# Kernel tuning notes

Measured on AMD Instinct MI355X. Metric: run time of the kernel, lower is better.

## Reference

```python
"""Hybrid parallel-branch decoder layer (Griffin-style gated merge) with two causal token mixers.

Branch A: chunked gMLP spatial gating (causal lower-triangular 128x128 mixing per channel group).
Branch B: RetNet multi-scale retention in chunkwise-recurrent form (rotary q/k, per-head decay).
Each branch is widened Mamba-style with a SiLU gate path, projected to D_MODEL, merged by
per-channel sigmoid gates, then passed through one output projection, followed by a DeepNorm
post-LayerNorm residual update.

Inputs : x (BATCH, SEQ, D_MODEL) float32 plus per-layer parameters stacked over DEPTH.
Output : (BATCH, SEQ, D_MODEL) float32.
"""
import jax, jax.numpy as jnp
from jax import lax
import numpy as np

D_MODEL = 2048
BATCH = 4
SEQ = 4096
DEPTH = 1

CHUNK = 128
A_WIDTH = D_MODEL
A_GROUPS = 8
A_GROUP_DIM = A_WIDTH // A_GROUPS
R_HEADS = 8
R_QK_DIM = D_MODEL // (2 * R_HEADS)
R_V_DIM = D_MODEL // R_HEADS
R_QK_WIDTH = R_HEADS * R_QK_DIM
R_V_WIDTH = R_HEADS * R_V_DIM
ROPE_BASE = 10000.0
LN_EPS = 1e-5
DEEPNORM_ALPHA = (2 * DEPTH) ** 0.25
DEEPNORM_BETA = (8 * DEPTH) ** -0.25

IN_WIDTHS = (A_WIDTH, A_WIDTH, A_WIDTH,
             R_QK_WIDTH, R_QK_WIDTH, R_V_WIDTH, R_V_WIDTH,
             D_MODEL, D_MODEL)
IN_WIDTH = sum(IN_WIDTHS)
IN_SPLITS = tuple(int(s) for s in np.cumsum(IN_WIDTHS)[:-1])


def standardize(x):
    xf = x.astype(jnp.float32)
    mu = jnp.mean(xf, axis=-1, keepdims=True)
    var = jnp.mean(jnp.square(xf - mu), axis=-1, keepdims=True)
    return ((xf - mu) * lax.rsqrt(var + LN_EPS)).astype(x.dtype)


def layer_norm(x, g, b):
    return standardize(x) * g + b


def rotary(x, positions):
    d = x.shape[-1]
    freqs = ROPE_BASE ** (-jnp.arange(0, d, 2, dtype=jnp.float32) / d)
    ang = positions.astype(jnp.float32)[:, None] * freqs[None, :]
    cos = jnp.cos(ang).astype(x.dtype)[None, :, None, :]
    sin = jnp.sin(ang).astype(x.dtype)[None, :, None, :]
    x1, x2 = x[..., : d // 2], x[..., d // 2:]
    return jnp.concatenate([x1 * cos - x2 * sin, x1 * sin + x2 * cos], axis=-1)


def spatial_gating(u, v, ln_g, ln_b, w_s, b_s):
    bsz, s, _ = v.shape
    n = s // CHUNK
    v = layer_norm(v, ln_g, ln_b).reshape(bsz, n, CHUNK, A_GROUPS, A_GROUP_DIM)
    causal = jnp.tril(jnp.ones((CHUNK, CHUNK), dtype=w_s.dtype))
    ws = w_s * causal[None]
    sv = jnp.einsum('gts,bnsgc->bntgc', ws, v) + b_s.T[None, None, :, :, None]
    return u * sv.reshape(bsz, s, A_WIDTH)


def retention(q, k, v):
    bsz, s, h, dk = q.shape
    dv = v.shape[-1]
    n = s // CHUNK
    dt = q.dtype
    log_gamma = jnp.log1p(-jnp.exp2(-5.0 - jnp.arange(h, dtype=jnp.float32)))
    idx = jnp.arange(CHUNK, dtype=jnp.float32)
    q = q.reshape(bsz, n, CHUNK, h, dk)
    k = (k * (dk ** -0.5)).reshape(bsz, n, CHUNK, h, dk)
    v = v.reshape(bsz, n, CHUNK, h, dv)
    rel = idx[:, None] - idx[None, :]
    decay = jnp.where(rel[None] >= 0,
                      jnp.exp(log_gamma[:, None, None] * jnp.maximum(rel, 0.0)[None]), 0.0).astype(dt)
    scores = jnp.einsum('bnthd,bnshd->bnhts', q, k) * decay[None, None]
    inner = jnp.einsum('bnhts,bnshe->bnthe', scores, v)
    w_state = jnp.exp(log_gamma[None, :] * (CHUNK - 1 - idx)[:, None]).astype(dt)
    kv = jnp.einsum('bnshd,bnshe->bnhde', k * w_state[None, None, :, :, None], v)
    chunk_decay = jnp.exp(log_gamma * CHUNK).astype(kv.dtype)[None, :, None, None]

    def step(state, kv_i):
        return state * chunk_decay + kv_i, state

    init = jnp.zeros((bsz, h, dk, dv), dtype=kv.dtype)
    _, r_prev = lax.scan(step, init, jnp.moveaxis(kv, 1, 0))
    r_prev = jnp.moveaxis(r_prev, 0, 1)
    cross_decay = jnp.exp(log_gamma[None, :] * (idx + 1.0)[:, None]).astype(dt)
    cross = jnp.einsum('bnthd,bnhde->bnthe', q, r_prev) * cross_decay[None, None, :, :, None]
    out = standardize(inner + cross)
    return out.reshape(bsz, s, h * dv)


def setup_inputs(seed: int = 0) -> dict:
    key = jax.random.key(seed)
    ks = jax.random.split(key, 13)
    f32 = jnp.float32
    nrm = lambda k, shape: jax.random.normal(k, shape, dtype=f32)
    x = nrm(ks[0], (BATCH, SEQ, D_MODEL))
    w_in = nrm(ks[1], (DEPTH, D_MODEL, IN_WIDTH)) * D_MODEL ** -0.5
    b_gate = 0.01 * nrm(ks[2], (DEPTH, 2 * D_MODEL))
    ln_v_g = 1.0 + 0.02 * nrm(ks[3], (DEPTH, A_WIDTH))
    ln_v_b = 0.02 * nrm(ks[4], (DEPTH, A_WIDTH))
    w_s = nrm(ks[5], (DEPTH, A_GROUPS, CHUNK, CHUNK)) * CHUNK ** -0.5
    b_s = 1.0 + 0.02 * nrm(ks[6], (DEPTH, A_GROUPS, CHUNK))
    w_oa = nrm(ks[7], (DEPTH, A_WIDTH, D_MODEL)) * (A_WIDTH ** -0.5) * DEEPNORM_BETA
    w_ob = nrm(ks[8], (DEPTH, R_V_WIDTH, D_MODEL)) * (R_V_WIDTH ** -0.5) * DEEPNORM_BETA
    w_out = nrm(ks[9], (DEPTH, D_MODEL, D_MODEL)) * (D_MODEL ** -0.5) * DEEPNORM_BETA
    ln_g = 1.0 + 0.02 * nrm(ks[10], (DEPTH, D_MODEL))
    ln_b = 0.02 * nrm(ks[11], (DEPTH, D_MODEL))
    return {"x": x, "w_in": w_in, "b_gate": b_gate, "ln_v_g": ln_v_g, "ln_v_b": ln_v_b,
            "w_s": w_s, "b_s": b_s, "w_oa": w_oa, "w_ob": w_ob, "w_out": w_out,
            "ln_g": ln_g, "ln_b": ln_b}


def reference(x, w_in, b_gate, ln_v_g, ln_v_b, w_s, b_s, w_oa, w_ob, w_out, ln_g, ln_b):
    bsz, s, _ = x.shape
    positions = jnp.arange(s, dtype=jnp.int32)
    for l in range(DEPTH):
        h = x @ w_in[l]
        a_u, a_v, a_z, r_q, r_k, r_v, r_z, g_a, g_b = jnp.split(h, IN_SPLITS, axis=-1)
        ya = spatial_gating(jax.nn.gelu(a_u), jax.nn.gelu(a_v), ln_v_g[l], ln_v_b[l], w_s[l], b_s[l])
        ya = (ya * jax.nn.silu(a_z)) @ w_oa[l]
        q = rotary(r_q.reshape(bsz, s, R_HEADS, R_QK_DIM), positions)
        k = rotary(r_k.reshape(bsz, s, R_HEADS, R_QK_DIM), positions)
        ret = retention(q, k, r_v.reshape(bsz, s, R_HEADS, R_V_DIM))
        yb = (ret * jax.nn.silu(r_z)) @ w_ob[l]
        ga = jax.nn.sigmoid(g_a + b_gate[l, :D_MODEL])
        gb = jax.nn.sigmoid(g_b + b_gate[l, D_MODEL:])
        out = (ga * ya + gb * yb) @ w_out[l]
        x = layer_norm(DEEPNORM_ALPHA * x + out, ln_g[l], ln_b[l])
    return x
```

## Files before the change

kernel.hip:

```cpp
#include <hip/hip_runtime.h>
#include <hip/hip_cooperative_groups.h>
#include <cstdio>
#include <cstdint>
#include <cmath>
namespace cg = cooperative_groups;

#ifndef MK_N_LAUNCHES
#define MK_N_LAUNCHES 1
#endif

#ifndef MIX_GATE
#define MIX_GATE 1
#endif
#ifndef MIX_KV
#define MIX_KV 1
#endif
#ifndef MIX_RET
#define MIX_RET 1
#endif
#define LAS __attribute__((address_space(3)))
#define GAS __attribute__((address_space(1)))
typedef unsigned short bf16_t;
typedef short bf16x8 __attribute__((ext_vector_type(8)));
typedef float f32x4 __attribute__((ext_vector_type(4)));
typedef float f32x2 __attribute__((ext_vector_type(2)));
typedef unsigned u32x4 __attribute__((ext_vector_type(4)));
typedef unsigned u32x2 __attribute__((ext_vector_type(2)));

constexpr int M = 16384, D = 2048, NIN = 16384, SEQ = 4096, NCH = 32  , CH = 128;
constexpr int NHEAD = 8, DK = 128, DV = 256;
constexpr float LN_EPS = 1e-5f;
constexpr float DN_ALPHA = 1.189207115002721f;
constexpr float K_SCALE = 0.08838834764831845f;

constexpr size_t MiB = 1u << 20;
constexpr size_t WS_CTL = 0;
constexpr size_t WS_WOA = 1 * MiB, WS_WOB = 9 * MiB, WS_WOUT = 17 * MiB;
constexpr size_t WS_CS = 25 * MiB;
constexpr size_t WS_WSM = 27 * MiB;
constexpr size_t WS_C2 = 27 * MiB + 512 * 1024;
constexpr size_t WS_VSTAT = 28 * MiB;
constexpr size_t WS_XB = 32 * MiB, WS_WIN = 96 * MiB;
constexpr size_t WS_UZ = 160 * MiB, WS_VT = 224 * MiB, WS_Q = 288 * MiB, WS_K = 320 * MiB, WS_RVT = 352 * MiB, WS_RZ = 416 * MiB;
// ... 645 lines not shown
            for (int s = 0; s <= t; ++s) inner += bf2f(ps[t * RS + s]) * bf2f(ks[e * RS + s]);
            for (int d = 0; d < 128; ++d) cross += bf2f(qs[t * RS + d]) * bf2f(rs_[e * RS + d]);
            const float o = inner + cross * __builtin_amdgcn_exp2f(lg * (float)(t + 1));
            oscr[t * 256 + eh * 128 + e] = o;
            const float s1 = wave_sum(o), s2 = wave_sum(o * o);
            if (F.lane == 0) { atomicAdd((float*)&st[t * 2], s1); atomicAdd((float*)&st[t * 2 + 1], s2); }
        }
        __syncthreads();
    }
    for (int eh = 0; eh < 2; ++eh)
        for (int t = th; t < 128; t += 4) {
            const float mean = st[t * 2] * (1.0f / 256.0f); float var = st[t * 2 + 1] * (1.0f / 256.0f) - mean * mean; var = var > 0.f ? var : 0.f;
            const float rstd = 1.0f / sqrtf(var + LN_EPS);
            const float o = oscr[t * 256 + eh * 128 + e];
            bf16_t* p = rz + (size_t)(t0 + t) * D + h * 256 + eh * 128 + e;
            *p = (bf16_t)f2bf((o - mean) * rstd * bf2f(*p));
        }
}

#define MFMA16(X, Y, C) __builtin_amdgcn_mfma_f32_16x16x32_bf16((X), (Y), (C), 0, 0, 0)
__device__ __forceinline__ bf16x8 ldfrag(const bf16_t* p) { return *(const bf16x8*)p; }
__device__ __forceinline__ bf16x8 pack8(const float (&v)[8]) { u32x4 w; w.x = pk2(v[0], v[1]); w.y = pk2(v[2], v[3]); w.z = pk2(v[4], v[5]); w.w = pk2(v[6], v[7]); return __builtin_bit_cast(bf16x8, w); }
__device__ __forceinline__ void unpack8(bf16x8 f, float (&v)[8]) { const u32x4 w = __builtin_bit_cast(u32x4, f); v[0] = bflo(w.x); v[1] = bfhi(w.x); v[2] = bflo(w.y); v[3] = bfhi(w.y); v[4] = bflo(w.z); v[5] = bfhi(w.z); v[6] = bflo(w.w); v[7] = bfhi(w.w); }

__device__ __forceinline__ void gate_task(const Args& a, int task, int lane) {
    unsigned char* ws = a.ws;
    const int w = task & 7, unit = task >> 3, g = unit & 7, n = (unit >> 3) & 31, b = unit >> 8;
    const int fr = lane & 15, fq = lane >> 4;
    const int t0 = b * SEQ + n * CH, cw = g * 256 + w * 32;
    const bf16_t* vTb = (const bf16_t*)(ws + WS_VT) + ((size_t)(b * NCH + n) * 2048 + cw) * CH;
    const float* vstat = (const float*)(ws + WS_VSTAT) + (size_t)t0 * 2;
    const bf16_t* wsm = (const bf16_t*)(ws + WS_WSM) + (size_t)g * CH * CH;
    const float* c2t = (const float*)(ws + WS_C2) + g * CH; const float* bst = a.in[6] + g * CH;
    bf16_t* uz = (bf16_t*)(ws + WS_UZ);
    bf16x8 xf[2][4];
    const int xrow = 8 * (fr >> 2) + (fr & 3);
#pragma unroll
    for (int kk = 0; kk < 4; ++kk) {
        float mu[8], rs[8];
        const f32x4* sp = (const f32x4*)(vstat + (size_t)(32 * kk + 8 * fq) * 2);
#pragma unroll
        for (int h2 = 0; h2 < 4; ++h2) { const f32x4 v = sp[h2];
            { const float m = v[0] * (1.0f / 2048.0f); float var = v[1] * (1.0f / 2048.0f) - m * m; var = var > 0.f ? var : 0.f; mu[2 * h2] = m; rs[2 * h2] = 1.0f / sqrtf(var + LN_EPS); }
            { const float m = v[2] * (1.0f / 2048.0f); float var = v[3] * (1.0f / 2048.0f) - m * m; var = var > 0.f ? var : 0.f; mu[2 * h2 + 1] = m; rs[2 * h2 + 1] = 1.0f / sqrtf(var + LN_EPS); } }
#pragma unroll
        for (int aa = 0; aa < 2; ++aa) {
            float v[8]; unpack8(ldfrag(vTb + (size_t)(xrow + 4 * aa) * CH + 32 * kk + 8 * fq), v);
#pragma unroll
            for (int q = 0; q < 8; ++q) v[q] = (v[q] - mu[q]) * rs[q];
            xf[aa][kk] = pack8(v);
        }
    }
    float lg8[8], lb8[8];
    { const f32x4* gp = (const f32x4*)(a.in[3] + cw + 8 * fq); const f32x4* bp = (const f32x4*)(a.in[4] + cw + 8 * fq);
      const f32x4 g0 = gp[0], g1 = gp[1], b0 = bp[0], b1 = bp[1];
#pragma unroll
      for (int j = 0; j < 4; ++j) { lg8[j] = g0[j]; lg8[4 + j] = g1[j]; lb8[j] = b0[j]; lb8[4 + j] = b1[j]; } }
#pragma unroll
    for (int tt = 0; tt < 8; ++tt) {
        const int t = 16 * tt + fr;
        f32x4 acc0 = (f32x4){0.f, 0.f, 0.f, 0.f}, acc1 = (f32x4){0.f, 0.f, 0.f, 0.f};
#pragma unroll
        for (int kk = 0; kk < 4; ++kk) if (kk <= (tt >> 1)) {
            const bf16x8 yf = ldfrag(wsm + (size_t)t * CH + 32 * kk + 8 * fq);
            acc0 = MFMA16(xf[0][kk], yf, acc0); acc1 = MFMA16(xf[1][kk], yf, acc1);
        }
        const float c2 = c2t[t], bs = bst[t];
        bf16_t* up = uz + (size_t)(t0 + t) * D + cw + 8 * fq;
        float u8[8]; unpack8(*(const bf16x8*)up, u8);
#pragma unroll
        for (int r = 0; r < 4; ++r) { u8[r] *= lg8[r] * acc0[r] + lb8[r] * c2 + bs; u8[4 + r] *= lg8[4 + r] * acc1[r] + lb8[4 + r] * c2 + bs; }
        *(bf16x8*)up = pack8(u8);
    }
}

__device__ __forceinline__ void kv_task(const Args& a, int task, int lane) {
    unsigned char* ws = a.ws;
    const int w = task & 7, unit = task >> 3, n = unit & 31, h = (unit >> 5) & 7, b = unit >> 8;
    const int fr = lane & 15, fq = lane >> 4;
    const bf16_t* rvTb = (const bf16_t*)(ws + WS_RVT) + ((size_t)(b * NCH + n) * 2048 + h * 256 + 32 * w) * CH;
    const bf16_t* kTb = (const bf16_t*)(ws + WS_KT) + ((size_t)(b * NCH + n) * 1024 + h * 128) * CH;
    bf16_t* kvT = (bf16_t*)(ws + WS_KVT) + (size_t)((b * 8 + h) * NCH + n) * (256 * 128) + (size_t)(32 * w) * 128;
    const float lg = a.lg2[h];
    bf16x8 yf[2][4];
#pragma unroll
    for (int kk = 0; kk < 4; ++kk) {
        float wd[8];
#pragma unroll
        for (int q = 0; q < 8; ++q) wd[q] = __builtin_amdgcn_exp2f(lg * (float)(127 - (32 * kk + 8 * fq + q)));
#pragma unroll
        for (int et = 0; et < 2; ++et) { float v[8]; unpack8(ldfrag(rvTb + (size_t)(16 * et + fr) * CH + 32 * kk + 8 * fq), v);
#pragma unroll
            for (int q = 0; q < 8; ++q) v[q] *= wd[q];
            yf[et][kk] = pack8(v); }
    }
    const int xrow = 8 * (fr >> 2) + (fr & 3);
#pragma unroll
    for (int dp = 0; dp < 4; ++dp) {
        f32x4 acc[2][2];
#pragma unroll
        for (int aa = 0; aa < 2; ++aa)
#pragma unroll
            for (int et = 0; et < 2; ++et) acc[aa][et] = (f32x4){0.f, 0.f, 0.f, 0.f};
#pragma unroll
        for (int kk = 0; kk < 4; ++kk)
#pragma unroll
            for (int aa = 0; aa < 2; ++aa) {
                const bf16x8 xf = ldfrag(kTb + (size_t)(32 * dp + xrow + 4 * aa) * CH + 32 * kk + 8 * fq);
                acc[aa][0] = MFMA16(xf, yf[0][kk], acc[aa][0]); acc[aa][1] = MFMA16(xf, yf[1][kk], acc[aa][1]);
            }
#pragma unroll
        for (int et = 0; et < 2; ++et) {
            const float v[8] = {acc[0][et][0], acc[0][et][1], acc[0][et][2], acc[0][et][3], acc[1][et][0], acc[1][et][1], acc[1][et][2], acc[1][et][3]};
            *(bf16x8*)(kvT + (size_t)(16 * et + fr) * 128 + 32 * dp + 8 * fq) = pack8(v);
        }
    }
}

__device__ __forceinline__ void ret_task(const Args& a, int task, int lane, int wave, LAS unsigned char* lds) {
    unsigned char* ws = a.ws;
    const int w = task & 7, unit = task >> 3, n = unit & 31, h = (unit >> 5) & 7, b = unit >> 8;
    const int fr = lane & 15, fq = lane >> 4;
    const int t0 = b * SEQ + n * CH, tl = 16 * w + fr;
    const bf16_t* qg = (const bf16_t*)(ws + WS_Q) + (size_t)(t0 + tl) * 1024 + h * 128;
    const bf16_t* kg = (const bf16_t*)(ws + WS_K) + (size_t)t0 * 1024 + h * 128;
    const bf16_t* rvTb = (const bf16_t*)(ws + WS_RVT) + ((size_t)(b * NCH + n) * 2048 + h * 256) * CH;
    const bf16_t* RTb = (const bf16_t*)(ws + WS_RT) + (size_t)((b * 8 + h) * NCH + n) * (256 * 128);
    bf16_t* rzp = (bf16_t*)(ws + WS_RZ) + (size_t)(t0 + tl) * D + h * 256;
    const float lg = a.lg2[h];
    const int xrow = 8 * (fr >> 2) + (fr & 3);
    const int nsb = (w >> 1) + 1;
    bf16x8 qf[4];
#pragma unroll
    for (int kk = 0; kk < 4; ++kk) qf[kk] = ldfrag(qg + 32 * kk + 8 * fq);
    bf16x8 pf[4];
#pragma unroll
    for (int sb = 0; sb < 4; ++sb) {
        pf[sb] = (bf16x8){0, 0, 0, 0, 0, 0, 0, 0};
        if (sb < nsb) {
            f32x4 s0 = (f32x4){0.f, 0.f, 0.f, 0.f}, s1 = (f32x4){0.f, 0.f, 0.f, 0.f};
#pragma unroll
            for (int kk = 0; kk < 4; ++kk) {
                const bf16x8 k0 = ldfrag(kg + (size_t)(32 * sb + xrow) * 1024 + 32 * kk + 8 * fq), k1 = ldfrag(kg + (size_t)(32 * sb + xrow + 4) * 1024 + 32 * kk + 8 * fq);
                s0 = MFMA16(k0, qf[kk], s0); s1 = MFMA16(k1, qf[kk], s1);
            }
            float p[8];
#pragma unroll
            for (int r = 0; r < 4; ++r) {
                const int sa = 32 * sb + 8 * fq + r, sbb = sa + 4;
                p[r] = (sa <= tl) ? s0[r] * __builtin_amdgcn_exp2f(lg * (float)(tl - sa)) : 0.f;
                p[4 + r] = (sbb <= tl) ? s1[r] * __builtin_amdgcn_exp2f(lg * (float)(tl - sbb)) : 0.f;
            }
            pf[sb] = pack8(p);
        }
        asm volatile("" ::: "memory");
    }
    const float cdec = __builtin_amdgcn_exp2f(lg * (float)(tl + 1));
    LAS f32x4* ol = (LAS f32x4*)(lds + wave * 16384) + lane;
    float sum = 0.f, sq = 0.f;
#pragma unroll 1
    for (int p = 0; p < 8; ++p) {
        f32x4 ai0 = (f32x4){0.f, 0.f, 0.f, 0.f}, ai1 = ai0, ac0 = ai0, ac1 = ai0;
        const bf16_t* vr = rvTb + (size_t)(32 * p + xrow) * CH + 8 * fq;
        const bf16_t* rr = RTb + (size_t)(32 * p + xrow) * 128 + 8 * fq;
#pragma unroll
        for (int sb = 0; sb < 4; ++sb) if (sb < nsb) {
            ai0 = MFMA16(ldfrag(vr + 32 * sb), pf[sb], ai0); ai1 = MFMA16(ldfrag(vr + 4 * CH + 32 * sb), pf[sb], ai1);
        }
#pragma unroll
        for (int kk = 0; kk < 4; ++kk) {
            ac0 = MFMA16(ldfrag(rr + 32 * kk), qf[kk], ac0); ac1 = MFMA16(ldfrag(rr + 4 * 128 + 32 * kk), qf[kk], ac1);
        }
        const f32x4 o0 = ai0 + ac0 * cdec, o1 = ai1 + ac1 * cdec;
        ol[(2 * p) * 64] = o0; ol[(2 * p + 1) * 64] = o1;
#pragma unroll
        for (int r = 0; r < 4; ++r) { sum += o0[r] + o1[r]; sq += o0[r] * o0[r] + o1[r] * o1[r]; }
    }
    sum += __shfl_xor(sum, 16); sum += __shfl_xor(sum, 32); sq += __shfl_xor(sq, 16); sq += __shfl_xor(sq, 32);
    const float mean = sum * (1.0f / 256.0f); float var = sq * (1.0f / 256.0f) - mean * mean; var = var > 0.f ? var : 0.f;
    const float rstd = 1.0f / sqrtf(var + LN_EPS);
#pragma unroll 1
    for (int p = 0; p < 8; ++p) {
        bf16_t* zp = rzp + 32 * p + 8 * fq;
        const f32x4 o0 = ol[(2 * p) * 64], o1 = ol[(2 * p + 1) * 64];
        float z[8]; unpack8(*(const bf16x8*)zp, z);
#pragma unroll
        for (int r = 0; r < 4; ++r) { z[r] *= (o0[r] - mean) * rstd; z[4 + r] *= (o1[r] - mean) * rstd; }
        *(bf16x8*)zp = pack8(z);
    }
}

__device__ __forceinline__ void ln_phase(const Frame& F, const Args& a) {
    const int gw = F.vcu * 8 + F.wave, NGW = F.G * 8;
    const float* g = a.in[10]; const float* bb = a.in[11];
    for (int m = gw; m < M; m += NGW) {
        f32x4* row = (f32x4*)(a.out + (size_t)m * D) + F.lane;
        f32x4 v[8]; float s = 0.f;
#pragma unroll
        for (int j = 0; j < 8; ++j) { v[j] = row[64 * j]; s += (v[j][0] + v[j][1]) + (v[j][2] + v[j][3]); }
        const float mean = wave_sum(s) * (1.0f / D); float s2 = 0.f;
#pragma unroll
        for (int j = 0; j < 8; ++j) { v[j] = v[j] - mean; s2 += (v[j][0] * v[j][0] + v[j][1] * v[j][1]) + (v[j][2] * v[j][2] + v[j][3] * v[j][3]); }
        const float rstd = 1.0f / sqrtf(wave_sum(s2) * (1.0f / D) + LN_EPS);
#pragma unroll
        for (int j = 0; j < 8; ++j) { const f32x4 gg = *((const f32x4*)g + F.lane + 64 * j), bv = *((const f32x4*)bb + F.lane + 64 * j); row[64 * j] = v[j] * rstd * gg + bv; }
    }
}

__global__ void __launch_bounds__(512, 2) mk_fwd(Args args) {
    extern __shared__ __attribute__((aligned(16))) unsigned char lds_raw[];
    Frame F;
    F.lds = (LAS unsigned char*)lds_raw;
    F.tid = threadIdx.x; F.lane = F.tid & 63; F.wave = __builtin_amdgcn_readfirstlane(F.tid >> 6);
    F.G = gridDim.x; { const int bx = blockIdx.x; F.vcu = (F.G % 8 == 0) ? (bx % 8) * (F.G / 8) + bx / 8 : bx; }
    unsigned char* ws = args.ws;
    const int lo = args.ph_lo, hi = args.ph_hi;
#define IN(k) (lo <= (k) && (k) < hi)
#define BOTH(k) (IN(k) && IN((k) + 1))
#if MK_XCD_BARRIER
    volatile LAS unsigned* MISC = (volatile LAS unsigned*)(F.lds + 131072 + 320);
    if (F.tid < 32) MISC[F.tid] = 0u;
    __syncthreads();
    XcdBarrier xbar; xbar.bar = (unsigned*)(ws + WS_CTL) + CW_BAR; xbar.x = 0; xbar.st = nullptr;
    if (hi - lo > 1) xbar = xcd_barrier_post((unsigned*)(ws + WS_CTL) + CW_BAR, MISC + 8);
#define GRID_BAR() do { xcd_barrier(xbar); } while (0)
#else
#define GRID_BAR() do { cg::this_grid().sync(); } while (0)
#endif

    if (IN(0)) { p0_prologue(F, args); if (BOTH(0)) GRID_BAR(); }
    if (IN(1)) {
        OrderP1 S{F.G, (int)blockIdx.x, (const char*)(ws + WS_XB), (const char*)(ws + WS_WIN)};
        EpiP1 E{ws, (bf16_t*)args.out, args.in[2]};
        pg8::gemm_phase<EpiP1, OrderP1>(F.lds, S, E);
        if (BOTH(1)) GRID_BAR();
    }
    if (IN(2)) {
#if MIX_GATE
        for (int task = F.vcu * 8 + F.wave; task < 8192; task += F.G * 8) gate_task(args, task, F.lane);
#else
        for (int u = F.vcu; u < 1024; u += F.G) naive_gate_unit(F, args, u);
#endif
#if MIX_KV
        for (int task = F.vcu * 8 + F.wave; task < 8192; task += F.G * 8) kv_task(args, task, F.lane);
#else
        for (int u = F.vcu; u < 1024; u += F.G) naive_kv_unit(F, args, u);
#endif
        __syncthreads();
        if (BOTH(2)) GRID_BAR();
    }
    if (IN(3)) { scan_phase(F, args); if (BOTH(3)) GRID_BAR(); }
    if (IN(4)) {
#if MIX_RET
        for (int task = F.vcu * 8 + F.wave; task < 8192; task += F.G * 8) ret_task(args, task, F.lane, F.wave, F.lds);
#else
        for (int u = F.vcu; u < 1024; u += F.G) naive_ret_unit(F, args, u);
#endif
        __syncthreads();
        if (BOTH(4)) GRID_BAR();
    }
    if (IN(5)) {
        OrderP3 S{F.G, (int)blockIdx.x, (const char*)(ws + WS_UZ), (const char*)(ws + WS_RZ), (const char*)(ws + WS_WOA), (const char*)(ws + WS_WOB)};
        EpiP3 E{(const bf16_t*)args.out, (const bf16_t*)args.out + (size_t)M * D, (bf16_t*)(ws + WS_MB)};
        pg8::gemm_phase<EpiP3, OrderP3>(F.lds, S, E);
        if (BOTH(5)) GRID_BAR();
    }
    if (IN(6)) {
        OrderP4 S{F.G, (int)blockIdx.x, (const char*)(ws + WS_MB), (const char*)(ws + WS_WOUT)};
        EpiP4 E{args.in[0], args.out};
        pg8::gemm_phase<EpiP4, OrderP4>(F.lds, S, E);
        if (BOTH(6)) GRID_BAR();
    }
    if (IN(7)) { ln_phase(F, args); }
#undef IN
#undef BOTH
}

extern "C" void kernel_launch(void* const* d_in, const int* in_sizes, int n_in, void* d_out, int out_size, void* d_ws, size_t ws_size, hipStream_t stream) {
    static int grid = 0;
    if (grid == 0) {
        if (n_in != 12 || out_size != M * D || ws_size < WS_END) { fprintf(stderr, "kernel_launch: unexpected shapes (n_in %d, out %d, ws %zu)\n", n_in, out_size, ws_size); grid = -1; return; }
        int dev = 0, cus = 0, per_cu = 0;
        if (hipGetDevice(&dev) != hipSuccess || hipDeviceGetAttribute(&cus, hipDeviceAttributeMultiprocessorCount, dev) != hipSuccess) { grid = -1; return; }
        if (hipFuncSetAttribute((const void*)mk_fwd, hipFuncAttributeMaxDynamicSharedMemorySize, LDS_BYTES) != hipSuccess) { fprintf(stderr, "kernel_launch: hipFuncSetAttribute failed\n"); grid = -1; return; }
        if (hipOccupancyMaxActiveBlocksPerMultiprocessor(&per_cu, (const void*)mk_fwd, 512, LDS_BYTES) != hipSuccess || per_cu < 1) { fprintf(stderr, "kernel_launch: occupancy query says %d blocks per CU\n", per_cu); grid = -1; return; }
        (void)hipGetLastError();
// ... 22 lines not shown
```

Measured before the change: 1.862 ms.

## Stage gate, kv and retention operands in swizzled LDS shared across waves

Adds LDS-staged versions of the gate, kv and retention mixing phases and enables them by default. The gate weight matrix is loaded once per block into swizzled LDS. The kv and retention phases now run one block-wide unit at a time, cooperatively loading K, V and R tiles into LDS so the eight waves no longer each reread them from global memory. The old per-wave paths also gain register prefetching and a double-buffered retention loop, but those stay disabled by default. The cost is extra __syncthreads per unit and more LDS and register use.

```diff
diff --git a/kernel.hip b/kernel.hip
--- a/kernel.hip
+++ b/kernel.hip
@@ -9,6 +9,15 @@
 #define MK_N_LAUNCHES 1
 #endif
 
+#ifndef MIX_LDS_GATE
+#define MIX_LDS_GATE 1
+#endif
+#ifndef MIX_LDS_KV
+#define MIX_LDS_KV 1
+#endif
+#ifndef MIX_LDS_RET
+#define MIX_LDS_RET 1
+#endif
 #ifndef MIX_GATE
 #define MIX_GATE 1
 #endif
@@ -720,45 +729,60 @@
     const float* vstat = (const float*)(ws + WS_VSTAT) + (size_t)t0 * 2;
     const bf16_t* wsm = (const bf16_t*)(ws + WS_WSM) + (size_t)g * CH * CH;
     const float* c2t = (const float*)(ws + WS_C2) + g * CH; const float* bst = a.in[6] + g * CH;
-    bf16_t* uz = (bf16_t*)(ws + WS_UZ);
-    bf16x8 xf[2][4];
+    bf16_t* uz = (bf16_t*)(ws + WS_UZ) + (size_t)t0 * D + cw + 8 * fq;
     const int xrow = 8 * (fr >> 2) + (fr & 3);
+    bf16x8 xraw[2][4]; f32x4 st4[4][4]; bf16x8 u8v[8]; float c2v[8], bsv[8]; bf16x8 yf[20];
 #pragma unroll
     for (int kk = 0; kk < 4; ++kk) {
-        float mu[8], rs[8];
-        const f32x4* sp = (const f32x4*)(vstat + (size_t)(32 * kk + 8 * fq) * 2);
-#pragma unroll
-        for (int h2 = 0; h2 < 4; ++h2) { const f32x4 v = sp[h2];
-            { const float m = v[0] * (1.0f / 2048.0f); float var = v[1] * (1.0f / 2048.0f) - m * m; var = var > 0.f ? var : 0.f; mu[2 * h2] = m; rs[2 * h2] = 1.0f / sqrtf(var + LN_EPS); }
-            { const float m = v[2] * (1.0f / 2048.0f); float var = v[3] * (1.0f / 2048.0f) - m * m; var = var > 0.f ? var : 0.f; mu[2 * h2 + 1] = m; rs[2 * h2 + 1] = 1.0f / sqrtf(var + LN_EPS); } }
-#pragma unroll
-        for (int aa = 0; aa < 2; ++aa) {
-            float v[8]; unpack8(ldfrag(vTb + (size_t)(xrow + 4 * aa) * CH + 32 * kk + 8 * fq), v);
-#pragma unroll
-            for (int q = 0; q < 8; ++q) v[q] = (v[q] - mu[q]) * rs[q];
-            xf[aa][kk] = pack8(v);
-        }
-    }
+#pragma unroll
+        for (int aa = 0; aa < 2; ++aa) xraw[aa][kk] = ldfrag(vTb + (size_t)(xrow + 4 * aa) * CH + 32 * kk + 8 * fq);
+#pragma unroll
+        for (int h2 = 0; h2 < 4; ++h2) st4[kk][h2] = *((const f32x4*)(vstat + (size_t)(32 * kk + 8 * fq) * 2) + h2);
+    }
+#pragma unroll
+    for (int tt = 0; tt < 8; ++tt) { u8v[tt] = *(const bf16x8*)(uz + (size_t)(16 * tt + fr) * D); c2v[tt] = c2t[16 * tt + fr]; bsv[tt] = bst[16 * tt + fr]; }
     float lg8[8], lb8[8];
     { const f32x4* gp = (const f32x4*)(a.in[3] + cw + 8 * fq); const f32x4* bp = (const f32x4*)(a.in[4] + cw + 8 * fq);
       const f32x4 g0 = gp[0], g1 = gp[1], b0 = bp[0], b1 = bp[1];
 #pragma unroll
       for (int j = 0; j < 4; ++j) { lg8[j] = g0[j]; lg8[4 + j] = g1[j]; lb8[j] = b0[j]; lb8[4 + j] = b1[j]; } }
-#pragma unroll
-    for (int tt = 0; tt < 8; ++tt) {
-        const int t = 16 * tt + fr;
-        f32x4 acc0 = (f32x4){0.f, 0.f, 0.f, 0.f}, acc1 = (f32x4){0.f, 0.f, 0.f, 0.f};
-#pragma unroll
-        for (int kk = 0; kk < 4; ++kk) if (kk <= (tt >> 1)) {
-            const bf16x8 yf = ldfrag(wsm + (size_t)t * CH + 32 * kk + 8 * fq);
-            acc0 = MFMA16(xf[0][kk], yf, acc0); acc1 = MFMA16(xf[1][kk], yf, acc1);
-        }
-        const float c2 = c2t[t], bs = bst[t];
-        bf16_t* up = uz + (size_t)(t0 + t) * D + cw + 8 * fq;
-        float u8[8]; unpack8(*(const bf16x8*)up, u8);
-#pragma unroll
-        for (int r = 0; r < 4; ++r) { u8[r] *= lg8[r] * acc0[r] + lb8[r] * c2 + bs; u8[4 + r] *= lg8[4 + r] * acc1[r] + lb8[4 + r] * c2 + bs; }
-        *(bf16x8*)up = pack8(u8);
+    bf16x8 xf[2][4];
+#pragma unroll
+    for (int kk = 0; kk < 4; ++kk) {
+        float mu[8], rs[8];
+#pragma unroll
+        for (int h2 = 0; h2 < 4; ++h2) { const f32x4 v = st4[kk][h2];
+            { const float m = v[0] * (1.0f / 2048.0f); float var = v[1] * (1.0f / 2048.0f) - m * m; var = var > 0.f ? var : 0.f; mu[2 * h2] = m; rs[2 * h2] = 1.0f / sqrtf(var + LN_EPS); }
+            { const float m = v[2] * (1.0f / 2048.0f); float var = v[3] * (1.0f / 2048.0f) - m * m; var = var > 0.f ? var : 0.f; mu[2 * h2 + 1] = m; rs[2 * h2 + 1] = 1.0f / sqrtf(var + LN_EPS); } }
+#pragma unroll
+        for (int aa = 0; aa < 2; ++aa) {
+            float v[8]; unpack8(xraw[aa][kk], v);
+#pragma unroll
+            for (int q = 0; q < 8; ++q) v[q] = (v[q] - mu[q]) * rs[q];
+            xf[aa][kk] = pack8(v);
+        }
+    }
+    asm volatile("" ::: "memory");
+    {
+        int yi = 0;
+#pragma unroll
+        for (int tt = 0; tt < 8; ++tt)
+#pragma unroll
+            for (int kk = 0; kk < 4; ++kk) if (kk <= (tt >> 1)) { yf[yi] = ldfrag(wsm + (size_t)(16 * tt + fr) * CH + 32 * kk + 8 * fq); ++yi; }
+    }
+    {
+        int yi = 0;
+#pragma unroll
+        for (int tt = 0; tt < 8; ++tt) {
+            f32x4 acc0 = (f32x4){0.f, 0.f, 0.f, 0.f}, acc1 = (f32x4){0.f, 0.f, 0.f, 0.f};
+#pragma unroll
+            for (int kk = 0; kk < 4; ++kk) if (kk <= (tt >> 1)) { acc0 = MFMA16(xf[0][kk], yf[yi], acc0); acc1 = MFMA16(xf[1][kk], yf[yi], acc1); ++yi; }
+            const float c2 = c2v[tt], bs = bsv[tt];
+            float u8[8]; unpack8(u8v[tt], u8);
+#pragma unroll
+            for (int r = 0; r < 4; ++r) { u8[r] *= lg8[r] * acc0[r] + lb8[r] * c2 + bs; u8[4 + r] *= lg8[4 + r] * acc1[r] + lb8[4 + r] * c2 + bs; }
+            *(bf16x8*)(uz + (size_t)(16 * tt + fr) * D) = pack8(u8);
+        }
     }
 }
 
@@ -770,6 +794,18 @@
     const bf16_t* kTb = (const bf16_t*)(ws + WS_KT) + ((size_t)(b * NCH + n) * 1024 + h * 128) * CH;
     bf16_t* kvT = (bf16_t*)(ws + WS_KVT) + (size_t)((b * 8 + h) * NCH + n) * (256 * 128) + (size_t)(32 * w) * 128;
     const float lg = a.lg2[h];
+    const int xrow = 8 * (fr >> 2) + (fr & 3);
+    bf16x8 yraw[2][4], xf[4][2][4];
+#pragma unroll
+    for (int kk = 0; kk < 4; ++kk)
+#pragma unroll
+        for (int et = 0; et < 2; ++et) yraw[et][kk] = ldfrag(rvTb + (size_t)(16 * et + fr) * CH + 32 * kk + 8 * fq);
+#pragma unroll
+    for (int dp = 0; dp < 4; ++dp)
+#pragma unroll
+        for (int aa = 0; aa < 2; ++aa)
+#pragma unroll
+            for (int kk = 0; kk < 4; ++kk) xf[dp][aa][kk] = ldfrag(kTb + (size_t)(32 * dp + xrow + 4 * aa) * CH + 32 * kk + 8 * fq);
     bf16x8 yf[2][4];
 #pragma unroll
     for (int kk = 0; kk < 4; ++kk) {
@@ -777,12 +813,11 @@
 #pragma unroll
         for (int q = 0; q < 8; ++q) wd[q] = __builtin_amdgcn_exp2f(lg * (float)(127 - (32 * kk + 8 * fq + q)));
 #pragma unroll
-        for (int et = 0; et < 2; ++et) { float v[8]; unpack8(ldfrag(rvTb + (size_t)(16 * et + fr) * CH + 32 * kk + 8 * fq), v);
+        for (int et = 0; et < 2; ++et) { float v[8]; unpack8(yraw[et][kk], v);
 #pragma unroll
             for (int q = 0; q < 8; ++q) v[q] *= wd[q];
             yf[et][kk] = pack8(v); }
     }
-    const int xrow = 8 * (fr >> 2) + (fr & 3);
 #pragma unroll
     for (int dp = 0; dp < 4; ++dp) {
         f32x4 acc[2][2];
@@ -793,10 +828,7 @@
 #pragma unroll
         for (int kk = 0; kk < 4; ++kk)
 #pragma unroll
-            for (int aa = 0; aa < 2; ++aa) {
-                const bf16x8 xf = ldfrag(kTb + (size_t)(32 * dp + xrow + 4 * aa) * CH + 32 * kk + 8 * fq);
-                acc[aa][0] = MFMA16(xf, yf[0][kk], acc[aa][0]); acc[aa][1] = MFMA16(xf, yf[1][kk], acc[aa][1]);
-            }
+            for (int aa = 0; aa < 2; ++aa) { acc[aa][0] = MFMA16(xf[dp][aa][kk], yf[0][kk], acc[aa][0]); acc[aa][1] = MFMA16(xf[dp][aa][kk], yf[1][kk], acc[aa][1]); }
 #pragma unroll
         for (int et = 0; et < 2; ++et) {
             const float v[8] = {acc[0][et][0], acc[0][et][1], acc[0][et][2], acc[0][et][3], acc[1][et][0], acc[1][et][1], acc[1][et][2], acc[1][et][3]};
@@ -805,6 +837,26 @@
     }
 }
 
+struct RetFrags { bf16x8 v[2][4], r[2][4]; };
+__device__ __forceinline__ void ret_load(RetFrags& f, const bf16_t* rvTb, const bf16_t* RTb, int p, int xrow, int fq, int nsb) {
+    const bf16_t* vr = rvTb + (size_t)(32 * p + xrow) * CH + 8 * fq;
+    const bf16_t* rr = RTb + (size_t)(32 * p + xrow) * 128 + 8 * fq;
+#pragma unroll
+    for (int sb = 0; sb < 4; ++sb) if (sb < nsb) { f.v[0][sb] = ldfrag(vr + 32 * sb); f.v[1][sb] = ldfrag(vr + 4 * CH + 32 * sb); }
+#pragma unroll
+    for (int kk = 0; kk < 4; ++kk) { f.r[0][kk] = ldfrag(rr + 32 * kk); f.r[1][kk] = ldfrag(rr + 4 * 128 + 32 * kk); }
+}
+__device__ __forceinline__ void ret_compute(const RetFrags& f, const bf16x8 (&pf)[4], const bf16x8 (&qf)[4], int nsb, float cdec, LAS f32x4* ol, int p, float& sum, float& sq) {
+    f32x4 ai0 = (f32x4){0.f, 0.f, 0.f, 0.f}, ai1 = ai0, ac0 = ai0, ac1 = ai0;
+#pragma unroll
+    for (int sb = 0; sb < 4; ++sb) if (sb < nsb) { ai0 = MFMA16(f.v[0][sb], pf[sb], ai0); ai1 = MFMA16(f.v[1][sb], pf[sb], ai1); }
+#pragma unroll
+    for (int kk = 0; kk < 4; ++kk) { ac0 = MFMA16(f.r[0][kk], qf[kk], ac0); ac1 = MFMA16(f.r[1][kk], qf[kk], ac1); }
+    const f32x4 o0 = ai0 + ac0 * cdec, o1 = ai1 + ac1 * cdec;
+    ol[(2 * p) * 64] = o0; ol[(2 * p + 1) * 64] = o1;
+#pragma unroll
+    for (int r = 0; r < 4; ++r) { sum += o0[r] + o1[r]; sq += o0[r] * o0[r] + o1[r] * o1[r]; }
+}
 __device__ __forceinline__ void ret_task(const Args& a, int task, int lane, int wave, LAS unsigned char* lds) {
     unsigned char* ws = a.ws;
     const int w = task & 7, unit = task >> 3, n = unit & 31, h = (unit >> 5) & 7, b = unit >> 8;
@@ -814,13 +866,19 @@
     const bf16_t* kg = (const bf16_t*)(ws + WS_K) + (size_t)t0 * 1024 + h * 128;
     const bf16_t* rvTb = (const bf16_t*)(ws + WS_RVT) + ((size_t)(b * NCH + n) * 2048 + h * 256) * CH;
     const bf16_t* RTb = (const bf16_t*)(ws + WS_RT) + (size_t)((b * 8 + h) * NCH + n) * (256 * 128);
-    bf16_t* rzp = (bf16_t*)(ws + WS_RZ) + (size_t)(t0 + tl) * D + h * 256;
+    bf16_t* rzp = (bf16_t*)(ws + WS_RZ) + (size_t)(t0 + tl) * D + h * 256 + 8 * fq;
     const float lg = a.lg2[h];
     const int xrow = 8 * (fr >> 2) + (fr & 3);
     const int nsb = (w >> 1) + 1;
-    bf16x8 qf[4];
+    bf16x8 qf[4], kf[4][2][4], zv[8];
 #pragma unroll
     for (int kk = 0; kk < 4; ++kk) qf[kk] = ldfrag(qg + 32 * kk + 8 * fq);
+#pragma unroll
+    for (int sb = 0; sb < 4; ++sb) if (sb < nsb) {
+#pragma unroll
+        for (int kk = 0; kk < 4; ++kk) { kf[sb][0][kk] = ldfrag(kg + (size_t)(32 * sb + xrow) * 1024 + 32 * kk + 8 * fq); kf[sb][1][kk] = ldfrag(kg + (size_t)(32 * sb + xrow + 4) * 1024 + 32 * kk + 8 * fq); }
+    }
+    RetFrags fa, fb;
     bf16x8 pf[4];
 #pragma unroll
     for (int sb = 0; sb < 4; ++sb) {
@@ -828,10 +886,7 @@
         if (sb < nsb) {
             f32x4 s0 = (f32x4){0.f, 0.f, 0.f, 0.f}, s1 = (f32x4){0.f, 0.f, 0.f, 0.f};
 #pragma unroll
-            for (int kk = 0; kk < 4; ++kk) {
-                const bf16x8 k0 = ldfrag(kg + (size_t)(32 * sb + xrow) * 1024 + 32 * kk + 8 * fq), k1 = ldfrag(kg + (size_t)(32 * sb + xrow + 4) * 1024 + 32 * kk + 8 * fq);
-                s0 = MFMA16(k0, qf[kk], s0); s1 = MFMA16(k1, qf[kk], s1);
-            }
+            for (int kk = 0; kk < 4; ++kk) { s0 = MFMA16(kf[sb][0][kk], qf[kk], s0); s1 = MFMA16(kf[sb][1][kk], qf[kk], s1); }
             float p[8];
 #pragma unroll
             for (int r = 0; r < 4; ++r) {
@@ -841,41 +896,249 @@
             }
             pf[sb] = pack8(p);
         }
-        asm volatile("" ::: "memory");
-    }
+    }
+    asm volatile("" ::: "memory");
+    ret_load(fa, rvTb, RTb, 0, xrow, fq, nsb);
     const float cdec = __builtin_amdgcn_exp2f(lg * (float)(tl + 1));
     LAS f32x4* ol = (LAS f32x4*)(lds + wave * 16384) + lane;
     float sum = 0.f, sq = 0.f;
 #pragma unroll 1
-    for (int p = 0; p < 8; ++p) {
-        f32x4 ai0 = (f32x4){0.f, 0.f, 0.f, 0.f}, ai1 = ai0, ac0 = ai0, ac1 = ai0;
-        const bf16_t* vr = rvTb + (size_t)(32 * p + xrow) * CH + 8 * fq;
-        const bf16_t* rr = RTb + (size_t)(32 * p + xrow) * 128 + 8 * fq;
-#pragma unroll
-        for (int sb = 0; sb < 4; ++sb) if (sb < nsb) {
-            ai0 = MFMA16(ldfrag(vr + 32 * sb), pf[sb], ai0); ai1 = MFMA16(ldfrag(vr + 4 * CH + 32 * sb), pf[sb], ai1);
-        }
-#pragma unroll
-        for (int kk = 0; kk < 4; ++kk) {
-            ac0 = MFMA16(ldfrag(rr + 32 * kk), qf[kk], ac0); ac1 = MFMA16(ldfrag(rr + 4 * 128 + 32 * kk), qf[kk], ac1);
-        }
-        const f32x4 o0 = ai0 + ac0 * cdec, o1 = ai1 + ac1 * cdec;
-        ol[(2 * p) * 64] = o0; ol[(2 * p + 1) * 64] = o1;
-#pragma unroll
-        for (int r = 0; r < 4; ++r) { sum += o0[r] + o1[r]; sq += o0[r] * o0[r] + o1[r] * o1[r]; }
-    }
+    for (int p = 0; p < 8; p += 2) {
+        ret_load(fb, rvTb, RTb, p + 1, xrow, fq, nsb);
+        ret_compute(fa, pf, qf, nsb, cdec, ol, p, sum, sq);
+        if (p + 2 < 8) ret_load(fa, rvTb, RTb, p + 2, xrow, fq, nsb);
+        ret_compute(fb, pf, qf, nsb, cdec, ol, p + 1, sum, sq);
+    }
+    asm volatile("" ::: "memory");
+#pragma unroll
+    for (int p = 0; p < 8; ++p) zv[p] = *(const bf16x8*)(rzp + 32 * p);
     sum += __shfl_xor(sum, 16); sum += __shfl_xor(sum, 32); sq += __shfl_xor(sq, 16); sq += __shfl_xor(sq, 32);
     const float mean = sum * (1.0f / 256.0f); float var = sq * (1.0f / 256.0f) - mean * mean; var = var > 0.f ? var : 0.f;
     const float rstd = 1.0f / sqrtf(var + LN_EPS);
-#pragma unroll 1
+#pragma unroll
     for (int p = 0; p < 8; ++p) {
-        bf16_t* zp = rzp + 32 * p + 8 * fq;
         const f32x4 o0 = ol[(2 * p) * 64], o1 = ol[(2 * p + 1) * 64];
-        float z[8]; unpack8(*(const bf16x8*)zp, z);
+        float z[8]; unpack8(zv[p], z);
 #pragma unroll
         for (int r = 0; r < 4; ++r) { z[r] *= (o0[r] - mean) * rstd; z[4 + r] *= (o1[r] - mean) * rstd; }
-        *(bf16x8*)zp = pack8(z);
-    }
+        *(bf16x8*)(rzp + 32 * p) = pack8(z);
+    }
+}
+
+
+__device__ __forceinline__ int swz_pair(int row, int ch) { return row * 256 + ((ch ^ ((((row >> 3) & 3) << 2) | (row & 3))) << 4); }
+__device__ __forceinline__ int swz_lin(int row, int ch) { return row * 256 + ((ch ^ (row & 15)) << 4); }
+__device__ __forceinline__ bf16x8 ldsfrag(LAS unsigned char* p) { return *(const LAS bf16x8*)p; }
+
+__device__ __forceinline__ void gate_task_lds(const Args& a, int task, int lane, LAS unsigned char* lds) {
+    unsigned char* ws = a.ws;
+    const int w = task & 7, unit = task >> 3, g = unit & 7, n = (unit >> 3) & 31, b = unit >> 8;
+    const int fr = lane & 15, fq = lane >> 4;
+    const int t0 = b * SEQ + n * CH, cw = g * 256 + w * 32;
+    const bf16_t* vTb = (const bf16_t*)(ws + WS_VT) + ((size_t)(b * NCH + n) * 2048 + cw) * CH;
+    const float* vstat = (const float*)(ws + WS_VSTAT) + (size_t)t0 * 2;
+    const float* c2t = (const float*)(ws + WS_C2) + g * CH; const float* bst = a.in[6] + g * CH;
+    bf16_t* uz = (bf16_t*)(ws + WS_UZ) + (size_t)t0 * D + cw + 8 * fq;
+    const int xrow = 8 * (fr >> 2) + (fr & 3);
+    bf16x8 xraw[2][4]; f32x4 st4[4][4]; bf16x8 u8v[8]; float c2v[8], bsv[8];
+#pragma unroll
+    for (int kk = 0; kk < 4; ++kk) {
+#pragma unroll
+        for (int aa = 0; aa < 2; ++aa) xraw[aa][kk] = ldfrag(vTb + (size_t)(xrow + 4 * aa) * CH + 32 * kk + 8 * fq);
+#pragma unroll
+        for (int h2 = 0; h2 < 4; ++h2) st4[kk][h2] = *((const f32x4*)(vstat + (size_t)(32 * kk + 8 * fq) * 2) + h2);
+    }
+#pragma unroll
+    for (int tt = 0; tt < 8; ++tt) { u8v[tt] = *(const bf16x8*)(uz + (size_t)(16 * tt + fr) * D); c2v[tt] = c2t[16 * tt + fr]; bsv[tt] = bst[16 * tt + fr]; }
+    float lg8[8], lb8[8];
+    { const f32x4* gp = (const f32x4*)(a.in[3] + cw + 8 * fq); const f32x4* bp = (const f32x4*)(a.in[4] + cw + 8 * fq);
+      const f32x4 g0 = gp[0], g1 = gp[1], b0 = bp[0], b1 = bp[1];
+#pragma unroll
+      for (int j = 0; j < 4; ++j) { lg8[j] = g0[j]; lg8[4 + j] = g1[j]; lb8[j] = b0[j]; lb8[4 + j] = b1[j]; } }
+    bf16x8 xf[2][4];
+#pragma unroll
+    for (int kk = 0; kk < 4; ++kk) {
+        float mu[8], rs[8];
+#pragma unroll
+        for (int h2 = 0; h2 < 4; ++h2) { const f32x4 v = st4[kk][h2];
+            { const float m = v[0] * (1.0f / 2048.0f); float var = v[1] * (1.0f / 2048.0f) - m * m; var = var > 0.f ? var : 0.f; mu[2 * h2] = m; rs[2 * h2] = 1.0f / sqrtf(var + LN_EPS); }
+            { const float m = v[2] * (1.0f / 2048.0f); float var = v[3] * (1.0f / 2048.0f) - m * m; var = var > 0.f ? var : 0.f; mu[2 * h2 + 1] = m; rs[2 * h2 + 1] = 1.0f / sqrtf(var + LN_EPS); } }
+#pragma unroll
+        for (int aa = 0; aa < 2; ++aa) {
+            float v[8]; unpack8(xraw[aa][kk], v);
+#pragma unroll
+            for (int q = 0; q < 8; ++q) v[q] = (v[q] - mu[q]) * rs[q];
+            xf[aa][kk] = pack8(v);
+        }
+    }
+    LAS unsigned char* yb = lds + fr * 256;
+    int cy[4];
+#pragma unroll
+    for (int kk = 0; kk < 4; ++kk) cy[kk] = ((4 * kk + fq) ^ fr) << 4;
+#pragma unroll
+    for (int tt = 0; tt < 8; ++tt) {
+        asm volatile("" ::: "memory");
+        f32x4 acc0 = (f32x4){0.f, 0.f, 0.f, 0.f}, acc1 = (f32x4){0.f, 0.f, 0.f, 0.f};
+#pragma unroll
+        for (int kk = 0; kk < 4; ++kk) if (kk <= (tt >> 1)) { const bf16x8 yf = ldsfrag(yb + tt * 4096 + cy[kk]); acc0 = MFMA16(xf[0][kk], yf, acc0); acc1 = MFMA16(xf[1][kk], yf, acc1); }
+        const float c2 = c2v[tt], bs = bsv[tt];
+        float u8[8]; unpack8(u8v[tt], u8);
+#pragma unroll
+        for (int r = 0; r < 4; ++r) { u8[r] *= lg8[r] * acc0[r] + lb8[r] * c2 + bs; u8[4 + r] *= lg8[4 + r] * acc1[r] + lb8[4 + r] * c2 + bs; }
+        *(bf16x8*)(uz + (size_t)(16 * tt + fr) * D) = pack8(u8);
+    }
+}
+
+__device__ __forceinline__ void kv_unit_lds(const Frame& F, const Args& a, int unit, int koff) {
+    unsigned char* ws = a.ws;
+    const int w = F.wave, lane = F.lane, n = unit & 31, h = (unit >> 5) & 7, b = unit >> 8;
+    const int fr = lane & 15, fq = lane >> 4;
+    const bf16_t* rvTb = (const bf16_t*)(ws + WS_RVT) + ((size_t)(b * NCH + n) * 2048 + h * 256 + 32 * w) * CH;
+    const bf16_t* kTb = (const bf16_t*)(ws + WS_KT) + ((size_t)(b * NCH + n) * 1024 + h * 128) * CH;
+    bf16_t* kvT = (bf16_t*)(ws + WS_KVT) + (size_t)((b * 8 + h) * NCH + n) * (256 * 128) + (size_t)(32 * w) * 128;
+    const float lg = a.lg2[h];
+    u32x4 kc[4];
+#pragma unroll
+    for (int j = 0; j < 4; ++j) { const int idx = F.tid + 512 * j; kc[j] = *(const u32x4*)(kTb + (size_t)(idx >> 4) * CH + (idx & 15) * 8); }
+    bf16x8 yraw[2][4];
+#pragma unroll
+    for (int kk = 0; kk < 4; ++kk)
+#pragma unroll
+        for (int et = 0; et < 2; ++et) yraw[et][kk] = ldfrag(rvTb + (size_t)(16 * et + fr) * CH + 32 * kk + 8 * fq);
+#pragma unroll
+    for (int j = 0; j < 4; ++j) { const int idx = F.tid + 512 * j; *(LAS u32x4*)(F.lds + koff + swz_pair(idx >> 4, idx & 15)) = kc[j]; }
+    bf16x8 yf[2][4];
+#pragma unroll
+    for (int kk = 0; kk < 4; ++kk) {
+        float wd[8];
+#pragma unroll
+        for (int q = 0; q < 8; ++q) wd[q] = __builtin_amdgcn_exp2f(lg * (float)(127 - (32 * kk + 8 * fq + q)));
+#pragma unroll
+        for (int et = 0; et < 2; ++et) { float v[8]; unpack8(yraw[et][kk], v);
+#pragma unroll
+            for (int q = 0; q < 8; ++q) v[q] *= wd[q];
+            yf[et][kk] = pack8(v); }
+    }
+    __syncthreads();
+    const int xrow = 8 * (fr >> 2) + (fr & 3);
+    LAS unsigned char* xb = F.lds + koff + xrow * 256;
+    int cx[4];
+#pragma unroll
+    for (int kk = 0; kk < 4; ++kk) cx[kk] = ((4 * kk + fq) ^ fr) << 4;
+#pragma unroll
+    for (int dp = 0; dp < 4; ++dp) {
+        f32x4 acc[2][2];
+#pragma unroll
+        for (int aa = 0; aa < 2; ++aa)
+#pragma unroll
+            for (int et = 0; et < 2; ++et) acc[aa][et] = (f32x4){0.f, 0.f, 0.f, 0.f};
+#pragma unroll
+        for (int kk = 0; kk < 4; ++kk)
+#pragma unroll
+            for (int aa = 0; aa < 2; ++aa) { const bf16x8 xf = ldsfrag(xb + (32 * dp + 4 * aa) * 256 + cx[kk]); acc[aa][0] = MFMA16(xf, yf[0][kk], acc[aa][0]); acc[aa][1] = MFMA16(xf, yf[1][kk], acc[aa][1]); }
+#pragma unroll
+        for (int et = 0; et < 2; ++et) {
+            const float v[8] = {acc[0][et][0], acc[0][et][1], acc[0][et][2], acc[0][et][3], acc[1][et][0], acc[1][et][1], acc[1][et][2], acc[1][et][3]};
+            *(bf16x8*)(kvT + (size_t)(16 * et + fr) * 128 + 32 * dp + 8 * fq) = pack8(v);
+        }
+    }
+}
+
+__device__ __forceinline__ void ret_unit_lds(const Frame& F, const Args& a, int unit) {
+    unsigned char* ws = a.ws;
+    const int w = F.wave, lane = F.lane, n = unit & 31, h = (unit >> 5) & 7, b = unit >> 8;
+    const int fr = lane & 15, fq = lane >> 4;
+    const int t0 = b * SEQ + n * CH, tl = 16 * w + fr;
+    const bf16_t* qg = (const bf16_t*)(ws + WS_Q) + (size_t)(t0 + tl) * 1024 + h * 128;
+    const bf16_t* kg = (const bf16_t*)(ws + WS_K) + (size_t)t0 * 1024 + h * 128;
+    const bf16_t* rvTb = (const bf16_t*)(ws + WS_RVT) + ((size_t)(b * NCH + n) * 2048 + h * 256) * CH;
+    const bf16_t* RTb = (const bf16_t*)(ws + WS_RT) + (size_t)((b * 8 + h) * NCH + n) * (256 * 128);
+    bf16_t* rzp = (bf16_t*)(ws + WS_RZ) + (size_t)(t0 + tl) * D + h * 256 + 8 * fq;
+    const float lg = a.lg2[h];
+    constexpr int KOFF = 0, VOFF = 32768, ROFF = 98304;
+    LAS unsigned char* L = F.lds;
+    { u32x4 kc[4], vc[8];
+#pragma unroll
+      for (int j = 0; j < 4; ++j) { const int idx = F.tid + 512 * j; kc[j] = *(const u32x4*)(kg + (size_t)(idx >> 4) * 1024 + (idx & 15) * 8); }
+#pragma unroll
+      for (int j = 0; j < 8; ++j) { const int idx = F.tid + 512 * j; vc[j] = *(const u32x4*)(rvTb + (size_t)idx * 8); }
+#pragma unroll
+      for (int j = 0; j < 4; ++j) { const int idx = F.tid + 512 * j; *(LAS u32x4*)(L + KOFF + swz_pair(idx >> 4, idx & 15)) = kc[j]; }
+#pragma unroll
+      for (int j = 0; j < 8; ++j) { const int idx = F.tid + 512 * j; *(LAS u32x4*)(L + VOFF + swz_pair(idx >> 4, idx & 15)) = vc[j]; } }
+    u32x4 rc[4];
+    { u32x4 r0[4];
+#pragma unroll
+      for (int j = 0; j < 4; ++j) { const int idx = F.tid + 512 * j; r0[j] = *(const u32x4*)(RTb + (size_t)idx * 8); }
+#pragma unroll
+      for (int j = 0; j < 4; ++j) { const int idx = F.tid + 512 * (j + 4); rc[j] = *(const u32x4*)(RTb + (size_t)idx * 8); }
+#pragma unroll
+      for (int j = 0; j < 4; ++j) { const int idx = F.tid + 512 * j; *(LAS u32x4*)(L + ROFF + swz_pair(idx >> 4, idx & 15)) = r0[j]; } }
+    bf16x8 qf[4];
+#pragma unroll
+    for (int kk = 0; kk < 4; ++kk) qf[kk] = ldfrag(qg + 32 * kk + 8 * fq);
+    __syncthreads();
+    const int xrow = 8 * (fr >> 2) + (fr & 3);
+    const int nsb = (w >> 1) + 1;
+    int cx[4];
+#pragma unroll
+    for (int kk = 0; kk < 4; ++kk) cx[kk] = xrow * 256 + (((4 * kk + fq) ^ fr) << 4);
+    bf16x8 pf[4];
+#pragma unroll
+    for (int sb = 0; sb < 4; ++sb) {
+        pf[sb] = (bf16x8){0, 0, 0, 0, 0, 0, 0, 0};
+        if (sb < nsb) {
+            f32x4 s0 = (f32x4){0.f, 0.f, 0.f, 0.f}, s1 = (f32x4){0.f, 0.f, 0.f, 0.f};
+#pragma unroll
+            for (int kk = 0; kk < 4; ++kk) { s0 = MFMA16(ldsfrag(L + KOFF + (32 * sb) * 256 + cx[kk]), qf[kk], s0); s1 = MFMA16(ldsfrag(L + KOFF + (32 * sb + 4) * 256 + cx[kk]), qf[kk], s1); }
+            float p[8];
+#pragma unroll
+            for (int r = 0; r < 4; ++r) {
+                const int sa = 32 * sb + 8 * fq + r, sbb = sa + 4;
+                p[r] = (sa <= tl) ? s0[r] * __builtin_amdgcn_exp2f(lg * (float)(tl - sa)) : 0.f;
+                p[4 + r] = (sbb <= tl) ? s1[r] * __builtin_amdgcn_exp2f(lg * (float)(tl - sbb)) : 0.f;
+            }
+            pf[sb] = pack8(p);
+        }
+    }
+    __syncthreads();
+#pragma unroll
+    for (int j = 0; j < 4; ++j) { const int idx = F.tid + 512 * j; *(LAS u32x4*)(L + KOFF + swz_pair(idx >> 4, idx & 15)) = rc[j]; }
+    f32x4 o[8][2];
+#pragma unroll
+    for (int p = 0; p < 8; ++p) {
+        f32x4 ai0 = (f32x4){0.f, 0.f, 0.f, 0.f}, ai1 = ai0;
+#pragma unroll
+        for (int sb = 0; sb < 4; ++sb) if (sb < nsb) { ai0 = MFMA16(ldsfrag(L + VOFF + (32 * p) * 256 + cx[sb]), pf[sb], ai0); ai1 = MFMA16(ldsfrag(L + VOFF + (32 * p + 4) * 256 + cx[sb]), pf[sb], ai1); }
+        o[p][0] = ai0; o[p][1] = ai1;
+    }
+    bf16x8 zv[8];
+#pragma unroll
+    for (int p = 0; p < 8; ++p) zv[p] = *(const bf16x8*)(rzp + 32 * p);
+    __syncthreads();
+    const float cdec = __builtin_amdgcn_exp2f(lg * (float)(tl + 1));
+    float sum = 0.f, sq = 0.f;
+#pragma unroll
+    for (int p = 0; p < 8; ++p) {
+        f32x4 ac0 = (f32x4){0.f, 0.f, 0.f, 0.f}, ac1 = ac0;
+        const int rb = (p < 4 ? ROFF : KOFF) + (32 * (p & 3)) * 256;
+#pragma unroll
+        for (int kk = 0; kk < 4; ++kk) { ac0 = MFMA16(ldsfrag(L + rb + cx[kk]), qf[kk], ac0); ac1 = MFMA16(ldsfrag(L + rb + 4 * 256 + cx[kk]), qf[kk], ac1); }
+        o[p][0] += ac0 * cdec; o[p][1] += ac1 * cdec;
+#pragma unroll
+        for (int r = 0; r < 4; ++r) { sum += o[p][0][r] + o[p][1][r]; sq += o[p][0][r] * o[p][0][r] + o[p][1][r] * o[p][1][r]; }
+    }
+    sum += __shfl_xor(sum, 16); sum += __shfl_xor(sum, 32); sq += __shfl_xor(sq, 16); sq += __shfl_xor(sq, 32);
+    const float mean = sum * (1.0f / 256.0f); float var = sq * (1.0f / 256.0f) - mean * mean; var = var > 0.f ? var : 0.f;
+    const float rstd = 1.0f / sqrtf(var + LN_EPS);
+#pragma unroll
+    for (int p = 0; p < 8; ++p) {
+        float z[8]; unpack8(zv[p], z);
+#pragma unroll
+        for (int r = 0; r < 4; ++r) { z[r] *= (o[p][0][r] - mean) * rstd; z[4 + r] *= (o[p][1][r] - mean) * rstd; }
+        *(bf16x8*)(rzp + 32 * p) = pack8(z);
+    }
+    __syncthreads();
 }
 
 __device__ __forceinline__ void ln_phase(const Frame& F, const Args& a) {
@@ -924,12 +1187,25 @@
         if (BOTH(1)) GRID_BAR();
     }
     if (IN(2)) {
-#if MIX_GATE
+#if MIX_LDS_GATE
+        {
+            const bf16_t* wsm = (const bf16_t*)(ws + WS_WSM) + (size_t)(F.vcu & 7) * CH * CH;
+            u32x4 wc4[4];
+#pragma unroll
+            for (int j = 0; j < 4; ++j) { const int idx = F.tid + 512 * j; wc4[j] = *(const u32x4*)(wsm + (size_t)idx * 8); }
+#pragma unroll
+            for (int j = 0; j < 4; ++j) { const int idx = F.tid + 512 * j; *(LAS u32x4*)(F.lds + swz_lin(idx >> 4, idx & 15)) = wc4[j]; }
+            __syncthreads();
+        }
+        for (int task = F.vcu * 8 + F.wave; task < 8192; task += F.G * 8) gate_task_lds(args, task, F.lane, F.lds);
+#elif MIX_GATE
         for (int task = F.vcu * 8 + F.wave; task < 8192; task += F.G * 8) gate_task(args, task, F.lane);
 #else
         for (int u = F.vcu; u < 1024; u += F.G) naive_gate_unit(F, args, u);
 #endif
-#if MIX_KV
+#if MIX_LDS_KV
+        { int par = 0; for (int u = F.vcu; u < 1024; u += F.G) { kv_unit_lds(F, args, u, 32768 + par * 32768); par ^= 1; } }
+#elif MIX_KV
         for (int task = F.vcu * 8 + F.wave; task < 8192; task += F.G * 8) kv_task(args, task, F.lane);
 #else
         for (int u = F.vcu; u < 1024; u += F.G) naive_kv_unit(F, args, u);
@@ -939,7 +1215,9 @@
     }
     if (IN(3)) { scan_phase(F, args); if (BOTH(3)) GRID_BAR(); }
     if (IN(4)) {
-#if MIX_RET
+#if MIX_LDS_RET
+        for (int u = F.vcu; u < 1024; u += F.G) ret_unit_lds(F, args, u);
+#elif MIX_RET
         for (int task = F.vcu * 8 + F.wave; task < 8192; task += F.G * 8) ret_task(args, task, F.lane, F.wave, F.lds);
 #else
         for (int u = F.vcu; u < 1024; u += F.G) naive_ret_unit(F, args, u);
```

Result: faster. 1.727 ms (-7.3%).
